# Kernel tuning notes

Hardware: AMD Instinct MI355X
Metric: run time of the kernel (lower is better)

## Reference

```python
import math
import jax, jax.numpy as jnp
from jax import lax

D_MODEL = 2048
BATCH = 4
SEQ = 2048
DEPTH = 1
DEC_BATCH = 128
DEC_SEQ = 4
PAST_LEN = 16384

MIX_WIDTH = D_MODEL
POOL_WIDTH = MIX_WIDTH // 2
SSM_WIDTH = MIX_WIDTH - POOL_WIDTH
POOL_WINDOWS = (2, 4, 8, 16)
N_POOL_GROUPS = len(POOL_WINDOWS)
POOL_GROUP = POOL_WIDTH // N_POOL_GROUPS
POOL_BUF = max(POOL_WINDOWS) - 1
SSM_GROUP = 16
N_SSM_GROUPS = SSM_WIDTH // SSM_GROUP
SSM_STATE = 64
N_MEM = 256
N_XHEADS = 4
XHEAD_DIM = D_MODEL // N_XHEADS
D_FF = -(-8 * D_MODEL // (3 * 256)) * 256
EPS = 1e-6
DT_MIN = 1e-3
DT_MAX = 1e-1


def _normal(k, shape, scale):
    return scale * jax.random.normal(k, shape, jnp.float32)


def _rmsnorm(x, g):
    xf = x.astype(jnp.float32)
    r = lax.rsqrt(jnp.mean(xf * xf, axis=-1, keepdims=True) + EPS)
    return (xf * r * g.astype(jnp.float32)).astype(x.dtype)


def _pool_mixer(u, buf, pos0, w_pool, pool_scale):
    f32 = jnp.float32
    bsz, t, c = u.shape
    z = jnp.concatenate([buf.astype(f32), u.astype(f32)], axis=1)
    cs = jnp.concatenate([jnp.zeros((bsz, 1, c), f32), jnp.cumsum(z, axis=1)], axis=1)
    end = cs[:, POOL_BUF + 1:]
    pos = pos0 + jnp.arange(t)
    means = []
    for g, w in enumerate(POOL_WINDOWS):
        sl = slice(g * POOL_GROUP, (g + 1) * POOL_GROUP)
        start = cs[:, POOL_BUF + 1 - w:POOL_BUF + 1 - w + t, sl]
        cnt = jnp.minimum(pos + 1, w).astype(f32)[None, :, None]
        means.append((end[..., sl] - start) / cnt)
    pooled = (jnp.concatenate(means, axis=-1) - u.astype(f32)).reshape(bsz, t, N_POOL_GROUPS, POOL_GROUP)
    out = jnp.einsum('btgc,gcd->btgd', pooled, w_pool.astype(f32)).reshape(bsz, t, POOL_WIDTH)
    out = out * pool_scale.astype(f32)
    new_buf = z[:, -POOL_BUF:].astype(u.dtype)
    return out.astype(u.dtype), new_buf


def _ssm_combine(e1, e2):
    a1, b1 = e1
    a2, b2 = e2
    return a1 * a2, a2 * b1 + b2


def _s5_mixer(u, h_re, h_im, lam_re, lam_im, log_step, b_re, b_im, c_re, c_im, d_skip, w_glu, b_glu):
    f32 = jnp.float32
    bsz, t, _ = u.shape
    uf = u.astype(f32).reshape(bsz, t, N_SSM_GROUPS, SSM_GROUP)
    lam = lax.complex(lam_re.astype(f32), lam_im.astype(f32))
    delta = jnp.exp(log_step.astype(f32))[:, None]
    a_bar = jnp.exp(lam * delta)
    b_bar = ((a_bar - 1.0) / lam)[..., None] * lax.complex(b_re.astype(f32), b_im.astype(f32))
    bu = jnp.einsum('gpc,btgc->btgp', b_bar, uf.astype(jnp.complex64))
    h0 = lax.complex(h_re.astype(f32), h_im.astype(f32))
    bu = bu.at[:, 0].add(a_bar * h0)
    a = jnp.broadcast_to(a_bar, bu.shape)
    _, s = lax.associative_scan(_ssm_combine, (a, bu), axis=1)
    y = (jnp.einsum('gcp,btgp->btgc', c_re.astype(f32), jnp.real(s))
         - jnp.einsum('gcp,btgp->btgc', c_im.astype(f32), jnp.imag(s)))
    y = (y + d_skip.astype(f32).reshape(N_SSM_GROUPS, SSM_GROUP) * uf).reshape(bsz, t, SSM_WIDTH)
    g = jax.nn.gelu(y)
    out = g * jax.nn.sigmoid(g @ w_glu.astype(f32) + b_glu.astype(f32))
    h_last = s[:, -1]
    return out.astype(u.dtype), jnp.real(h_last).astype(h_re.dtype), jnp.imag(h_last).astype(h_im.dtype)


def _memory_kv(mem, g_mem, w_k, w_v):
    bsz, m, _ = mem.shape
    mn = _rmsnorm(mem, g_mem)
    k = (mn @ w_k).reshape(bsz, m, N_XHEADS, XHEAD_DIM)
    v = (mn @ w_v).reshape(bsz, m, N_XHEADS, XHEAD_DIM)
    return k, v


def _cross_attn(h, mem_k, mem_v, w_q, w_o):
    f32 = jnp.float32
    bsz, t, _ = h.shape
    q = (h @ w_q).reshape(bsz, t, N_XHEADS, XHEAD_DIM)
    sc = jnp.einsum('bthd,bmhd->bhtm', q.astype(f32), mem_k.astype(f32)) * (XHEAD_DIM ** -0.5)
    p = jax.nn.softmax(sc, axis=-1)
    o = jnp.einsum('bhtm,bmhd->bthd', p, mem_v.astype(f32)).astype(h.dtype).reshape(bsz, t, D_MODEL)
    return o @ w_o


def _layer(x, pool_buf, h_re, h_im, mem_k, mem_v, pos0, lw):
    h = _rmsnorm(x, lw['g_mix'])
    p = h @ lw['w_in']
    u_pool, u_ssm = p[..., :POOL_WIDTH], p[..., POOL_WIDTH:]
    pool_out, new_buf = _pool_mixer(u_pool, pool_buf, pos0, lw['w_pool'], lw['pool_scale'])
    ssm_out, new_re, new_im = _s5_mixer(u_ssm, h_re, h_im, lw['lam_re'], lw['lam_im'], lw['log_step'],
                                        lw['b_re'], lw['b_im'], lw['c_re'], lw['c_im'], lw['d'],
                                        lw['w_glu'], lw['b_glu'])
    x = x + jnp.concatenate([pool_out, ssm_out], axis=-1) @ lw['w_out']
    x = x + _cross_attn(_rmsnorm(x, lw['g_cross']), mem_k, mem_v, lw['w_q'], lw['w_o'])
    h = _rmsnorm(x, lw['g_ffn'])
    x = x + (jax.nn.silu(h @ lw['w_gate']) * (h @ lw['w_up'])) @ lw['w_down']
    return x, new_buf, new_re, new_im


def setup_inputs(seed: int = 0) -> dict:
    key = jax.random.key(seed)
    k = jax.random.split(key, 34)
    f32 = jnp.float32
    G, P = N_SSM_GROUPS, SSM_STATE
    lam_im = jnp.broadcast_to(jnp.pi * jnp.arange(P, dtype=f32), (DEPTH, G, P))
    return {
        'x_prompt': _normal(k[0], (BATCH, SEQ, D_MODEL), 1.0),
        'x_sample': _normal(k[1], (DEC_BATCH, DEC_SEQ, D_MODEL), 1.0),
        'mem_prompt': _normal(k[2], (BATCH, N_MEM, D_MODEL), 1.0),
        'state_pool_buf': _normal(k[3], (DEPTH, DEC_BATCH, POOL_BUF, POOL_WIDTH), 1.0),
        'state_ssm_re': _normal(k[4], (DEPTH, DEC_BATCH, G, P), 0.1),
        'state_ssm_im': _normal(k[5], (DEPTH, DEC_BATCH, G, P), 0.1),
        'cache_mem_k': _normal(k[6], (DEPTH, DEC_BATCH, N_MEM, N_XHEADS, XHEAD_DIM), 1.0),
        'cache_mem_v': _normal(k[7], (DEPTH, DEC_BATCH, N_MEM, N_XHEADS, XHEAD_DIM), 1.0),
        'g_mix': 1.0 + _normal(k[8], (DEPTH, D_MODEL), 0.02),
        'w_in': _normal(k[9], (DEPTH, D_MODEL, MIX_WIDTH), D_MODEL ** -0.5),
        'w_pool': _normal(k[10], (DEPTH, N_POOL_GROUPS, POOL_GROUP, POOL_GROUP), POOL_GROUP ** -0.5),
        'pool_scale': 1.0 + _normal(k[11], (DEPTH, POOL_WIDTH), 0.02),
        'ssm_lam_re': -0.5 + _normal(k[12], (DEPTH, G, P), 0.01),
        'ssm_lam_im': lam_im,
        'ssm_log_step': jax.random.uniform(k[13], (DEPTH, G), f32, math.log(DT_MIN), math.log(DT_MAX)),
        'ssm_b_re': _normal(k[14], (DEPTH, G, P, SSM_GROUP), (2 * SSM_GROUP) ** -0.5),
        'ssm_b_im': _normal(k[15], (DEPTH, G, P, SSM_GROUP), (2 * SSM_GROUP) ** -0.5),
        'ssm_c_re': _normal(k[16], (DEPTH, G, SSM_GROUP, P), P ** -0.5),
        'ssm_c_im': _normal(k[17], (DEPTH, G, SSM_GROUP, P), P ** -0.5),
        'ssm_d': _normal(k[18], (DEPTH, SSM_WIDTH), 1.0),
        'w_glu': _normal(k[19], (DEPTH, SSM_WIDTH, SSM_WIDTH), SSM_WIDTH ** -0.5),
        'b_glu': _normal(k[20], (DEPTH, SSM_WIDTH), 0.01),
        'w_out': _normal(k[21], (DEPTH, MIX_WIDTH, D_MODEL), MIX_WIDTH ** -0.5),
        'g_cross': 1.0 + _normal(k[22], (DEPTH, D_MODEL), 0.02),
        'g_mem': 1.0 + _normal(k[23], (DEPTH, D_MODEL), 0.02),
        'w_q': _normal(k[24], (DEPTH, D_MODEL, D_MODEL), D_MODEL ** -0.5),
        'w_k': _normal(k[25], (DEPTH, D_MODEL, D_MODEL), D_MODEL ** -0.5),
        'w_v': _normal(k[26], (DEPTH, D_MODEL, D_MODEL), D_MODEL ** -0.5),
        'w_o': _normal(k[27], (DEPTH, D_MODEL, D_MODEL), D_MODEL ** -0.5),
        'g_ffn': 1.0 + _normal(k[28], (DEPTH, D_MODEL), 0.02),
        'w_gate': _normal(k[29], (DEPTH, D_MODEL, D_FF), D_MODEL ** -0.5),
        'w_up': _normal(k[30], (DEPTH, D_MODEL, D_FF), D_MODEL ** -0.5),
        'w_down': _normal(k[31], (DEPTH, D_FF, D_MODEL), D_FF ** -0.5),
        'g_final': 1.0 + _normal(k[32], (D_MODEL,), 0.02),
    }


def reference(x_prompt, x_sample, mem_prompt, state_pool_buf, state_ssm_re, state_ssm_im,
              cache_mem_k, cache_mem_v, g_mix, w_in, w_pool, pool_scale, ssm_lam_re, ssm_lam_im,
              ssm_log_step, ssm_b_re, ssm_b_im, ssm_c_re, ssm_c_im, ssm_d, w_glu, b_glu, w_out,
              g_cross, g_mem, w_q, w_k, w_v, w_o, g_ffn, w_gate, w_up, w_down, g_final):
    bsz = x_prompt.shape[0]
    yp, ys = x_prompt, x_sample
    pb_p, re_p, im_p, mk_p, mv_p, pb_s, re_s, im_s = [], [], [], [], [], [], [], []
    for l in range(DEPTH):
        lw = {
            'g_mix': g_mix[l], 'w_in': w_in[l], 'w_pool': w_pool[l], 'pool_scale': pool_scale[l],
            'lam_re': ssm_lam_re[l], 'lam_im': ssm_lam_im[l], 'log_step': ssm_log_step[l],
            'b_re': ssm_b_re[l], 'b_im': ssm_b_im[l], 'c_re': ssm_c_re[l], 'c_im': ssm_c_im[l],
            'd': ssm_d[l], 'w_glu': w_glu[l], 'b_glu': b_glu[l], 'w_out': w_out[l],
            'g_cross': g_cross[l], 'w_q': w_q[l], 'w_o': w_o[l],
            'g_ffn': g_ffn[l], 'w_gate': w_gate[l], 'w_up': w_up[l], 'w_down': w_down[l],
        }
        mk, mv = _memory_kv(mem_prompt, g_mem[l], w_k[l], w_v[l])
        zero_buf = jnp.zeros((bsz, POOL_BUF, POOL_WIDTH), x_prompt.dtype)
        zero_h = jnp.zeros((bsz, N_SSM_GROUPS, SSM_STATE), state_ssm_re.dtype)
        yp, nb, nr, ni = _layer(yp, zero_buf, zero_h, zero_h, mk, mv, 0, lw)
        pb_p.append(nb); re_p.append(nr); im_p.append(ni); mk_p.append(mk); mv_p.append(mv)
        ys, nb, nr, ni = _layer(ys, state_pool_buf[l], state_ssm_re[l], state_ssm_im[l],
                                cache_mem_k[l], cache_mem_v[l], PAST_LEN, lw)
        pb_s.append(nb); re_s.append(nr); im_s.append(ni)
    y_prompt = _rmsnorm(yp, g_final)
    y_sample = _rmsnorm(ys, g_final)
    return (y_prompt, y_sample, jnp.stack(pb_p), jnp.stack(re_p), jnp.stack(im_p), jnp.stack(mk_p),
            jnp.stack(mv_p), jnp.stack(pb_s), jnp.stack(re_s), jnp.stack(im_s))
```

## Files before the change

### kernel.hip

```cpp
#include <hip/hip_runtime.h>
#include <hip/hip_cooperative_groups.h>
#include <cstdio>
#include <cstdint>
namespace cg = cooperative_groups;

#define LAS __attribute__((address_space(3)))
typedef unsigned short bf16_t;
typedef short bf16x8 __attribute__((ext_vector_type(8)));
typedef float f32x4 __attribute__((ext_vector_type(4)));
typedef float f32x16 __attribute__((ext_vector_type(16)));
typedef unsigned u32x4 __attribute__((ext_vector_type(4)));
typedef unsigned u32x2 __attribute__((ext_vector_type(2)));

constexpr int D = 2048, SEQ = 2048, NB = 4, MP = NB * SEQ, DB = 128, DS = 4, MS = DB * DS, M = MP + MS;
constexpr int PW = 1024, NG = 64, NMEM = 256, NH = 4, HD = 512, FF = 5632, PBUF = 15;
constexpr float EPS = 1e-6f;

constexpr size_t OUT_Y = 0;
constexpr size_t OUT_PBP = (size_t)M * D;
constexpr size_t OUT_REP = OUT_PBP + (size_t)NB * PBUF * PW;
constexpr size_t OUT_IMP = OUT_REP + (size_t)NB * NG * 64;
constexpr size_t OUT_MK = OUT_IMP + (size_t)NB * NG * 64;
constexpr size_t OUT_MV = OUT_MK + (size_t)NB * NMEM * D;
constexpr size_t OUT_PBS = OUT_MV + (size_t)NB * NMEM * D;
// ... 518 lines not shown
                const float inv = __builtin_amdgcn_rcpf((sv[0] + sv[1]) + (sv[2] + sv[3]));
#pragma unroll
                for (int bj = 0; bj < 2; ++bj) {
                    const int col = bj * 128 + wc * 32 + 8 * fq;
                    st_bf16x8(PR + ((size_t)u.job * SEQ + u.pm * 256 + r) * 256 + col, acc[ai][bj][m][0] * inv, acc[ai][bj][m][1] * inv);
                }
            }
        LDS_WAIT(); __builtin_amdgcn_s_barrier(); asm volatile("" ::: "memory");
    }
};
}
using pg8::Unit;

enum { I_XP = 0, I_XS = 1, I_MEM = 2, I_PBUF = 3, I_SRE = 4, I_SIM = 5, I_CK = 6, I_CV = 7, I_GMIX = 8, I_WIN = 9, I_WPOOL = 10, I_PSCALE = 11,
       I_LRE = 12, I_LIM = 13, I_LSTEP = 14, I_BRE = 15, I_BIM = 16, I_CRE = 17, I_CIM = 18, I_SSMD = 19, I_WGLU = 20, I_BGLU = 21, I_WOUT = 22,
       I_GCROSS = 23, I_GMEM = 24, I_WQ = 25, I_WK = 26, I_WV = 27, I_WO = 28, I_GFFN = 29, I_WGATE = 30, I_WUP = 31, I_WDOWN = 32, I_GFINAL = 33 };
struct Args {
    const float* in[34];
    float* out; unsigned char* ws;
};

struct CvItem { const float* src; bf16_t* dst; const float* gk; float sc; int N, ldt; };
__device__ __forceinline__ void cv_load(const CvItem& it, f32x4 (&v)[8], float (&g)[8], int lane) {
#pragma unroll
    for (int i = 0; i < 8; ++i) { const int kk = (lane >> 3) + 8 * i; v[i] = *(const f32x4*)(it.src + (size_t)kk * it.N + 4 * (lane & 7)); g[i] = it.gk ? it.gk[kk] : 1.0f; }
}
__device__ __forceinline__ void cv_finish(const CvItem& it, const f32x4 (&v)[8], const float (&g)[8], LAS float* scr, int lane) {
#pragma unroll
    for (int i = 0; i < 8; ++i) { const int kk = (lane >> 3) + 8 * i; const float m = g[i] * it.sc; LAS float* d = scr + kk * 33 + 4 * (lane & 7);
        d[0] = v[i][0] * m; d[1] = v[i][1] * m; d[2] = v[i][2] * m; d[3] = v[i][3] * m; }
    LDS_WAIT(); __builtin_amdgcn_wave_barrier();
    const int c = lane & 7;
#pragma unroll
    for (int j = 0; j < 4; ++j) { const int n = (lane >> 3) + 8 * j; const LAS float* q = scr + (8 * c) * 33 + n;
        u32x4 o; o.x = cvt_pk_bf16(q[0 * 33], q[1 * 33]); o.y = cvt_pk_bf16(q[2 * 33], q[3 * 33]); o.z = cvt_pk_bf16(q[4 * 33], q[5 * 33]); o.w = cvt_pk_bf16(q[6 * 33], q[7 * 33]);
        *(u32x4*)(it.dst + (size_t)n * it.ldt + 8 * c) = o; }
    LDS_WAIT(); __builtin_amdgcn_wave_barrier();
}
__device__ __forceinline__ void rms_row_to_bf16(const float* xrow, const float* g, bf16_t* orow, int lane) {
    const f32x4* xr = (const f32x4*)xrow + lane; const f32x4* gr = (const f32x4*)g + lane;
    f32x4 v[8]; float s = 0.f;
#pragma unroll
    for (int j = 0; j < 8; ++j) { v[j] = xr[64 * j]; s += (v[j][0] * v[j][0] + v[j][1] * v[j][1]) + (v[j][2] * v[j][2] + v[j][3] * v[j][3]); }
    const float rstd = rsqrtf(wave_sum(s) * (1.0f / D) + EPS);
    u32x2* o8 = (u32x2*)orow + lane;
#pragma unroll
    for (int j = 0; j < 8; ++j) { const f32x4 gg = gr[64 * j]; u32x2 w; w.x = cvt_pk_bf16(v[j][0] * rstd * gg[0], v[j][1] * rstd * gg[1]); w.y = cvt_pk_bf16(v[j][2] * rstd * gg[2], v[j][3] * rstd * gg[3]); o8[64 * j] = w; }
}
__device__ __forceinline__ void cmul(float ar, float ai, float br, float bi, float& cr, float& ci) { cr = ar * br - ai * bi; ci = ar * bi + ai * br; }

__device__ __forceinline__ void ssm_chan(const float* lam_re, const float* lam_im, float delta, int g, int ch, float& ar, float& ai, float& kr, float& ki) {
    const float lr = lam_re[g * 64 + ch], li = lam_im[g * 64 + ch];
    const float mag = expf(lr * delta);
    double rev = (double)li * (double)delta * 0.15915494309189535; rev -= __builtin_rint(rev);
    const float rv = (float)rev;
    ar = mag * __builtin_amdgcn_cosf(rv); ai = mag * __builtin_amdgcn_sinf(rv);
    const float nr = ar - 1.0f, ni = ai, den = 1.0f / (lr * lr + li * li);
    kr = (nr * lr + ni * li) * den; ki = (ni * lr - nr * li) * den;
}

__device__ __forceinline__ void ssm_tables(const Args& A, int g, int lane) {
    const float* lam_re = A.in[I_LRE]; const float* lam_im = A.in[I_LIM]; const float* log_step = A.in[I_LSTEP];
    const float* b_re = A.in[I_BRE]; const float* b_im = A.in[I_BIM]; const float* c_re = A.in[I_CRE]; const float* c_im = A.in[I_CIM];
    float* ABAR = (float*)(A.ws + O_ABAR); bf16_t* BB = (bf16_t*)(A.ws + O_BB); bf16_t* CM = (bf16_t*)(A.ws + O_CM);
    const float delta = expf(log_step[g]);
    {
        float ar, ai, kr, ki; ssm_chan(lam_re, lam_im, delta, g, lane, ar, ai, kr, ki);
        float pr = ar, pi = ai;
#pragma unroll
        for (int s = 0; s < 7; ++s) { float tr, ti; cmul(pr, pi, pr, pi, tr, ti); pr = tr; pi = ti; }
        *(f32x4*)(ABAR + ((size_t)g * 64 + lane) * 4) = (f32x4){ar, ai, pr, pi};
    }
    {
        const int j = lane & 31, hi = lane >> 5;
#pragma unroll
        for (int half = 0; half < 2; ++half) {
            const int ch = j + 32 * half; float ar, ai, kr, ki; ssm_chan(lam_re, lam_im, delta, g, ch, ar, ai, kr, ki);
            float vr[8], vi[8];
#pragma unroll
            for (int i = 0; i < 8; ++i) { const int c = 8 * hi + i; const float br = b_re[((size_t)g * 64 + ch) * 16 + c], bi = b_im[((size_t)g * 64 + ch) * 16 + c]; cmul(kr, ki, br, bi, vr[i], vi[i]); }
            u32x4 wr_, wi_;
            wr_.x = cvt_pk_bf16(vr[0], vr[1]); wr_.y = cvt_pk_bf16(vr[2], vr[3]); wr_.z = cvt_pk_bf16(vr[4], vr[5]); wr_.w = cvt_pk_bf16(vr[6], vr[7]);
            wi_.x = cvt_pk_bf16(vi[0], vi[1]); wi_.y = cvt_pk_bf16(vi[2], vi[3]); wi_.z = cvt_pk_bf16(vi[4], vi[5]); wi_.w = cvt_pk_bf16(vi[6], vi[7]);
            *(u32x4*)(BB + (((size_t)g * 4 + half) * 64 + lane) * 8) = wr_;
            *(u32x4*)(BB + (((size_t)g * 4 + 2 + half) * 64 + lane) * 8) = wi_;
        }
    }
    {
        const int c = lane & 15, fq = lane >> 4;
#pragma unroll
        for (int ks = 0; ks < 4; ++ks) {
            float v[8];
#pragma unroll
            for (int i = 0; i < 8; ++i) { const int k = 32 * ks + 8 * fq + i, jj = k >> 2, sel = k & 3, ch = jj + 32 * (sel >> 1);
                v[i] = (sel & 1) ? -c_im[((size_t)g * 16 + c) * 64 + ch] : c_re[((size_t)g * 16 + c) * 64 + ch]; }
            u32x4 w; w.x = cvt_pk_bf16(v[0], v[1]); w.y = cvt_pk_bf16(v[2], v[3]); w.z = cvt_pk_bf16(v[4], v[5]); w.w = cvt_pk_bf16(v[6], v[7]);
            *(u32x4*)(CM + (((size_t)g * 4 + ks) * 64 + lane) * 8) = w;
        }
    }
}

constexpr int I_SQ = (D / 64) * (D / 32);
constexpr int I_POOL = 4 * (256 / 64) * (256 / 32);
constexpr int I_GLU = (1024 / 64) * (1024 / 32);
constexpr int I_FF = (D / 64) * (FF / 32);
constexpr int I_DN = (FF / 64) * (D / 32);
constexpr int NITEMS = 6 * I_SQ + I_POOL + I_GLU + 2 * I_FF + I_DN, NEARLY = 3 * I_SQ;
__device__ __forceinline__ CvItem cv_decode(const Args& A, int r) {
    unsigned char* ws = A.ws; CvItem it; it.gk = nullptr; it.sc = 1.f;
    const float* W; bf16_t* WT; int N, ldt, k0, n0, row0; const float* gkb = nullptr;
    if (r < 6 * I_SQ) {
        const int mtx = r / I_SQ; r -= mtx * I_SQ; const int kb = r / (D / 32), nb = r % (D / 32);
        N = D; ldt = D; k0 = 64 * kb; n0 = 32 * nb; row0 = n0;
        switch (mtx) {
            case 0: W = A.in[I_WIN]; WT = (bf16_t*)(ws + O_WIN); break;
            case 1: W = A.in[I_WK]; WT = (bf16_t*)(ws + O_WKV); break;
            case 2: W = A.in[I_WV]; WT = (bf16_t*)(ws + O_WKV); row0 += D; break;
            case 3: W = A.in[I_WOUT]; WT = (bf16_t*)(ws + O_WOUT); break;
            case 4: W = A.in[I_WQ]; WT = (bf16_t*)(ws + O_WQ); gkb = A.in[I_GCROSS]; it.sc = 0.04419417382415922f; break;
            default: W = A.in[I_WO]; WT = (bf16_t*)(ws + O_WO); break;
        }
    } else if ((r -= 6 * I_SQ) < I_POOL) {
        const int gg = r / 32, q = r % 32, kb = q / 8, nb = q % 8;
        W = A.in[I_WPOOL] + (size_t)gg * 65536; WT = (bf16_t*)(ws + O_WPOOL); N = 256; ldt = 256; k0 = 64 * kb; n0 = 32 * nb; row0 = gg * 256 + n0;
    } else if ((r -= I_POOL) < I_GLU) {
        const int kb = r / 32, nb = r % 32; W = A.in[I_WGLU]; WT = (bf16_t*)(ws + O_WGLU); N = 1024; ldt = 1024; k0 = 64 * kb; n0 = 32 * nb; row0 = n0;
    } else if ((r -= I_GLU) < 2 * I_FF) {
        const int up = r / I_FF; r -= up * I_FF; const int kb = r / (FF / 32), nb = r % (FF / 32);
        W = up ? A.in[I_WUP] : A.in[I_WGATE]; WT = (bf16_t*)(ws + O_WGU); N = FF; ldt = D; k0 = 64 * kb; n0 = 32 * nb; row0 = (n0 >> 7) * 256 + up * 128 + (n0 & 127); gkb = A.in[I_GFFN];
    } else {
        r -= 2 * I_FF; const int kb = r / (D / 32), nb = r % (D / 32);
        W = A.in[I_WDOWN]; WT = (bf16_t*)(ws + O_WDN); N = D; ldt = FF; k0 = 64 * kb; n0 = 32 * nb; row0 = n0;
    }
    it.src = W + (size_t)k0 * N + n0; it.dst = WT + (size_t)row0 * ldt + k0; it.gk = gkb ? gkb + k0 : nullptr; it.N = N; it.ldt = ldt;
    return it;
}
__device__ __forceinline__ void convert_weights(const Args& A, LAS unsigned char* lds, int lo, int hi, int gw, int NGW, const int wv) {
    const int tid = opaque_tid(wv), lane = tid & 63, wave = __builtin_amdgcn_readfirstlane(tid >> 6);
    LAS float* scr = (LAS float*)(lds + wave * 16384);
    if (gw < 0) return;
    int it = lo + gw; if (it >= hi) return;
    CvItem cur = cv_decode(A, it); f32x4 va[8]; float ga[8]; cv_load(cur, va, ga, lane);
    for (;;) {
        const int nit = it + NGW; const bool hn = nit < hi;
        CvItem nx = cur; f32x4 vb[8]; float gb[8];
        if (hn) { nx = cv_decode(A, nit); cv_load(nx, vb, gb, lane); }
        cv_finish(cur, va, ga, scr, lane);
        if (!hn) break;
        cur = nx; it = nit;
#pragma unroll
        for (int i = 0; i < 8; ++i) { va[i] = vb[i]; ga[i] = gb[i]; }
    }
}
__device__ __forceinline__ void phase0_rest(const Args& A, int G, const int wv) {
    const int tid = opaque_tid(wv), lane = tid & 63, wave = __builtin_amdgcn_readfirstlane(tid >> 6);
    const int gw = blockIdx.x * 8 + wave, NGW = G * 8;
    unsigned char* ws = A.ws;
    for (int m = gw; m < M + 1024; m += NGW) {
        if (m < MP) rms_row_to_bf16(A.in[I_XP] + (size_t)m * D, A.in[I_GMIX], (bf16_t*)(ws + O_HMIX) + (size_t)m * D, lane);
        else if (m < M) rms_row_to_bf16(A.in[I_XS] + (size_t)(m - MP) * D, A.in[I_GMIX], (bf16_t*)(ws + O_HMIX) + (size_t)m * D, lane);
        else rms_row_to_bf16(A.in[I_MEM] + (size_t)(m - M) * D, A.in[I_GMEM], (bf16_t*)(ws + O_MN) + (size_t)(m - M) * D, lane);
    }
    for (int g = gw; g < NG; g += NGW) ssm_tables(A, g, lane);
    {
        const f32x4* src = (const f32x4*)A.in[I_PBUF]; f32x4* dst = (f32x4*)(A.out + OUT_PBS);
        const int total = DB * 11 * (PW / 4);
        for (int i = blockIdx.x * 512 + tid; i < total; i += G * 512) { const int b = i / (11 * 256), r = i % (11 * 256); dst[(size_t)b * (15 * 256) + r] = src[(size_t)b * (15 * 256) + 4 * 256 + r]; }
    }
}

__device__ __forceinline__ void acc8(float (&s)[8], u32x4 w) {
    s[0] += bf_lo(w.x); s[1] += bf_hi(w.x); s[2] += bf_lo(w.y); s[3] += bf_hi(w.y); s[4] += bf_lo(w.z); s[5] += bf_hi(w.z); s[6] += bf_lo(w.w); s[7] += bf_hi(w.w);
}
template <int W>
__device__ __forceinline__ void pooled_prompt_item(const bf16_t* P, bf16_t* PO, int row0, int col) {
    const int t0 = row0 & (SEQ - 1);
    u32x4 z[W + 7];
#pragma unroll
    for (int i = 0; i < W + 7; ++i) {
        const int t = t0 - (W - 1) + i;
        z[i] = (u32x4){0u, 0u, 0u, 0u};
        if (t >= 0) z[i] = *(const u32x4*)(P + (size_t)(row0 - (W - 1) + i) * D + col);
    }
    float s[8] = {0.f, 0.f, 0.f, 0.f, 0.f, 0.f, 0.f, 0.f};
#pragma unroll
    for (int i = 0; i < W - 1; ++i) acc8(s, z[i]);
#pragma unroll
    for (int o = 0; o < 8; ++o) {
        const u32x4 uw = z[o + W - 1];
        acc8(s, uw);
        const int n = (t0 + o + 1 < W) ? t0 + o + 1 : W; const float ic = 1.0f / (float)n;
        u32x4 ow;
        ow.x = cvt_pk_bf16(s[0] * ic - bf_lo(uw.x), s[1] * ic - bf_hi(uw.x)); ow.y = cvt_pk_bf16(s[2] * ic - bf_lo(uw.y), s[3] * ic - bf_hi(uw.y));
        ow.z = cvt_pk_bf16(s[4] * ic - bf_lo(uw.z), s[5] * ic - bf_hi(uw.z)); ow.w = cvt_pk_bf16(s[6] * ic - bf_lo(uw.w), s[7] * ic - bf_hi(uw.w));
        *(u32x4*)(PO + (size_t)(row0 + o) * 1024 + col) = ow;
        const u32x4 zo = z[o];
        s[0] -= bf_lo(zo.x); s[1] -= bf_hi(zo.x); s[2] -= bf_lo(zo.y); s[3] -= bf_hi(zo.y); s[4] -= bf_lo(zo.z); s[5] -= bf_hi(zo.z); s[6] -= bf_lo(zo.w); s[7] -= bf_hi(zo.w);
    }
}
template <int W>
__device__ __forceinline__ void pooled_sample_item(const bf16_t* P, bf16_t* PO, const float* sbuf, int b, int col) {
    float h[W - 1][8];
#pragma unroll
    for (int i = 0; i < W - 1; ++i) { const float* q = sbuf + ((size_t)b * PBUF + (PBUF - (W - 1) + i)) * PW + col; const f32x4 a = *(const f32x4*)q, c = *(const f32x4*)(q + 4);
        h[i][0] = a[0]; h[i][1] = a[1]; h[i][2] = a[2]; h[i][3] = a[3]; h[i][4] = c[0]; h[i][5] = c[1]; h[i][6] = c[2]; h[i][7] = c[3]; }
    u32x4 z[4];
#pragma unroll
    for (int t = 0; t < 4; ++t) z[t] = *(const u32x4*)(P + ((size_t)MP + b * 4 + t) * D + col);
    float s[8] = {0.f, 0.f, 0.f, 0.f, 0.f, 0.f, 0.f, 0.f};
#pragma unroll
    for (int i = 0; i < W - 1; ++i)
#pragma unroll
        for (int j = 0; j < 8; ++j) s[j] += h[i][j];
    const float ic = 1.0f / (float)W;
#pragma unroll
    for (int t = 0; t < 4; ++t) {
        const u32x4 uw = z[t];
        acc8(s, uw);
        u32x4 o;
        o.x = cvt_pk_bf16(s[0] * ic - bf_lo(uw.x), s[1] * ic - bf_hi(uw.x)); o.y = cvt_pk_bf16(s[2] * ic - bf_lo(uw.y), s[3] * ic - bf_hi(uw.y));
        o.z = cvt_pk_bf16(s[4] * ic - bf_lo(uw.z), s[5] * ic - bf_hi(uw.z)); o.w = cvt_pk_bf16(s[6] * ic - bf_lo(uw.w), s[7] * ic - bf_hi(uw.w));
        *(u32x4*)(PO + ((size_t)MP + b * 4 + t) * 1024 + col) = o;
        if (t < W - 1) {
#pragma unroll
            for (int j = 0; j < 8; ++j) s[j] -= h[t < W - 1 ? t : 0][j];
        } else {
            const u32x4 zo = z[t - (W - 1) >= 0 ? t - (W - 1) : 0];
            s[0] -= bf_lo(zo.x); s[1] -= bf_hi(zo.x); s[2] -= bf_lo(zo.y); s[3] -= bf_hi(zo.y); s[4] -= bf_lo(zo.z); s[5] -= bf_hi(zo.z); s[6] -= bf_lo(zo.w); s[7] -= bf_hi(zo.w);
        }
    }
}
__device__ __forceinline__ void pooled_phase(const Args& A, int G, const int wv) {
    const bf16_t* P = (const bf16_t*)(A.ws + O_P); bf16_t* PO = (bf16_t*)(A.ws + O_POOLED); const float* sbuf = A.in[I_PBUF];
    const int tid0 = blockIdx.x * 512 + opaque_tid(wv);
    for (int it = tid0; it < 4 * 1024 * 32; it += G * 512) {
        const int g = it >> 15, rb = (it >> 5) & 1023, col = g * 256 + (it & 31) * 8, row0 = rb * 8;
        if (g == 0) pooled_prompt_item<2>(P, PO, row0, col); else if (g == 1) pooled_prompt_item<4>(P, PO, row0, col);
        else if (g == 2) pooled_prompt_item<8>(P, PO, row0, col); else pooled_prompt_item<16>(P, PO, row0, col);
    }
    for (int it = tid0; it < 4 * DB * 32; it += G * 512) {
        const int g = it >> 12, b = (it >> 5) & (DB - 1), col = g * 256 + (it & 31) * 8;
        if (g == 0) pooled_sample_item<2>(P, PO, sbuf, b, col); else if (g == 1) pooled_sample_item<4>(P, PO, sbuf, b, col);
        else if (g == 2) pooled_sample_item<8>(P, PO, sbuf, b, col); else pooled_sample_item<16>(P, PO, sbuf, b, col);
    }
}

struct SsmCtx {
    bf16x8 BB[4], CMf[4];
    float a[4];
    float dsk[4];
    float s[4];
};
template <int MODE>
__device__ __forceinline__ void ssm_sub(SsmCtx& cx, const bf16_t* P, bf16_t* Gout, int g, const bf16x8 af  ,
                                        const size_t (&yrow)[2]  , LAS unsigned char* tile, int lane,
                                        const float* h_re, const float* h_im, float* o_re, float* o_im, int sbatch0  ) {
    const int j = lane & 31, hi = lane >> 5, fr = lane & 15, fq = lane >> 4;
    u32x2 uwp[2] = {(u32x2){0u, 0u}, (u32x2){0u, 0u}};
    if (MODE != 0) { uwp[0] = *(const u32x2*)(P + yrow[0] * D + 1024 + 16 * g + 4 * fq); uwp[1] = *(const u32x2*)(P + yrow[1] * D + 1024 + 16 * g + 4 * fq); }
    const f32x16 z = {0.f, 0.f, 0.f, 0.f, 0.f, 0.f, 0.f, 0.f, 0.f, 0.f, 0.f, 0.f, 0.f, 0.f, 0.f, 0.f};
    const f32x16 r0 = __builtin_amdgcn_mfma_f32_32x32x16_bf16(af, cx.BB[0], z, 0, 0, 0);
    const f32x16 r1 = __builtin_amdgcn_mfma_f32_32x32x16_bf16(af, cx.BB[1], z, 0, 0, 0);
    const f32x16 i0 = __builtin_amdgcn_mfma_f32_32x32x16_bf16(af, cx.BB[2], z, 0, 0, 0);
    const f32x16 i1 = __builtin_amdgcn_mfma_f32_32x32x16_bf16(af, cx.BB[3], z, 0, 0, 0);
    float sr0 = cx.s[0], si0 = cx.s[1], sr1 = cx.s[2], si1 = cx.s[3];
    const float ar0 = cx.a[0], ai0 = cx.a[1], ar1 = cx.a[2], ai1 = cx.a[3];
#pragma unroll
    for (int r = 0; r < 16; ++r) {
        if (MODE == 2 && (r & 3) == 0) {
            const size_t o = ((size_t)(sbatch0 + (r >> 2)) * NG + g) * 64 + j;
            sr0 = h_re[o]; si0 = h_im[o]; sr1 = h_re[o + 32]; si1 = h_im[o + 32];
        }
        const float nr0 = fmaf(ar0, sr0, fmaf(-ai0, si0, r0[r])), ni0 = fmaf(ar0, si0, fmaf(ai0, sr0, i0[r]));
        const float nr1 = fmaf(ar1, sr1, fmaf(-ai1, si1, r1[r])), ni1 = fmaf(ar1, si1, fmaf(ai1, sr1, i1[r]));
        sr0 = nr0; si0 = ni0; sr1 = nr1; si1 = ni1;
        if (MODE != 0) { u32x2 w; w.x = cvt_pk_bf16(sr0, si0); w.y = cvt_pk_bf16(sr1, si1); *(LAS u32x2*)(tile + (16 * hi + r) * 272 + 8 * j) = w; }
        if (MODE == 2 && (r & 3) == 3) {
            const size_t o = ((size_t)(sbatch0 + (r >> 2)) * NG + g) * 64 + j;
            o_re[o] = sr0; o_im[o] = si0; o_re[o + 32] = sr1; o_im[o + 32] = si1;
        }
    }
    cx.s[0] = sr0; cx.s[1] = si0; cx.s[2] = sr1; cx.s[3] = si1;
    if (MODE != 0) {
        LDS_WAIT(); __builtin_amdgcn_wave_barrier();
#pragma unroll
        for (int tg = 0; tg < 2; ++tg) {
            f32x4 y = {0.f, 0.f, 0.f, 0.f};
#pragma unroll
            for (int ks = 0; ks < 4; ++ks) {
                const bf16x8 sf = *(const LAS bf16x8*)(tile + (16 * tg + fr) * 272 + (32 * ks + 8 * fq) * 2);
                y = __builtin_amdgcn_mfma_f32_16x16x32_bf16(cx.CMf[ks], sf, y, 0, 0, 0);
            }
            const u32x2 uw = uwp[tg];
            const float y0 = gelu_tanh(y[0] + cx.dsk[0] * bf_lo(uw.x)), y1 = gelu_tanh(y[1] + cx.dsk[1] * bf_hi(uw.x));
            const float y2 = gelu_tanh(y[2] + cx.dsk[2] * bf_lo(uw.y)), y3 = gelu_tanh(y[3] + cx.dsk[3] * bf_hi(uw.y));
            u32x2 o; o.x = cvt_pk_bf16(y0, y1); o.y = cvt_pk_bf16(y2, y3);
            *(u32x2*)(Gout + yrow[tg] * 1024 + 16 * g + 4 * fq) = o;
        }
    }
}

__device__ __forceinline__ void ssm_load_ctx(SsmCtx& cx, const Args& A, int g, int lane) {
    const bf16_t* BB = (const bf16_t*)(A.ws + O_BB); const bf16_t* CM = (const bf16_t*)(A.ws + O_CM); const float* ABAR = (const float*)(A.ws + O_ABAR);
    const int j = lane & 31, fq = lane >> 4;
#pragma unroll
    for (int i = 0; i < 4; ++i) { cx.BB[i] = *(const bf16x8*)(BB + (((size_t)g * 4 + i) * 64 + lane) * 8); cx.CMf[i] = *(const bf16x8*)(CM + (((size_t)g * 4 + i) * 64 + lane) * 8); }
    const f32x4 a0 = *(const f32x4*)(ABAR + ((size_t)g * 64 + j) * 4), a1 = *(const f32x4*)(ABAR + ((size_t)g * 64 + j + 32) * 4);
    cx.a[0] = a0[0]; cx.a[1] = a0[1]; cx.a[2] = a1[0]; cx.a[3] = a1[1];
    const f32x4 dv = *(const f32x4*)(A.in[I_SSMD] + 16 * g + 4 * fq);
    cx.dsk[0] = dv[0]; cx.dsk[1] = dv[1]; cx.dsk[2] = dv[2]; cx.dsk[3] = dv[3];
}

__device__ __forceinline__ void ssm_phase(const Args& A, LAS unsigned char* lds, int G, const int wv) {
    const int tid = opaque_tid(wv), lane = tid & 63, w = __builtin_amdgcn_readfirstlane(tid >> 6);
    const int j = lane & 31, hi = lane >> 5, fr = lane & 15;
    const bf16_t* P = (const bf16_t*)(A.ws + O_P); bf16_t* Gout = (bf16_t*)(A.ws + O_G);
    const float* ABAR = (const float*)(A.ws + O_ABAR);
    LAS unsigned char* tile = lds + w * 8704;
    LAS f32x4* EL = (LAS f32x4*)(lds + 8 * 8704);
    const int arow_i = lane & 31, own = (arow_i >> 2) & 1, rloc = 4 * (arow_i >> 3) + (arow_i & 3);
    for (int un = blockIdx.x; un < NB * NG; un += G) {
        const int b = un >> 6, g = un & 63;
        SsmCtx cx; ssm_load_ctx(cx, A, g, lane);
        const f32x4 p0 = *(const f32x4*)(ABAR + ((size_t)g * 64 + j) * 4), p1 = *(const f32x4*)(ABAR + ((size_t)g * 64 + j + 32) * 4);
        const size_t rowb = (size_t)b * SEQ;
        size_t yrow[2];
        cx.s[0] = cx.s[1] = cx.s[2] = cx.s[3] = 0.f;
        const bf16_t* abase = P + (rowb + (2 * w + own) * 128 + rloc) * D + 1024 + 16 * g + 8 * hi;
        bf16x8 af = *(const bf16x8*)abase;
        for (int k = 0; k < 8; ++k) {
            const bf16x8 afn = *(const bf16x8*)(abase + (size_t)(16 * ((k + 1) & 7)) * D);
            yrow[0] = 0; yrow[1] = 0;
            ssm_sub<0>(cx, P, Gout, g, af, yrow, tile, lane, nullptr, nullptr, nullptr, nullptr, 0);
            af = afn;
        }
        EL[(2 * w + hi) * 32 + j] = (f32x4){cx.s[0], cx.s[1], cx.s[2], cx.s[3]};
        LDS_WAIT(); __syncthreads();
        {
            float sr0 = 0.f, si0 = 0.f, sr1 = 0.f, si1 = 0.f; const int wk = 2 * w + hi;
            for (int q = 0; q < 15; ++q) {
                if (q < wk) { const f32x4 e = EL[q * 32 + j]; float tr, ti;
                    cmul(p0[2], p0[3], sr0, si0, tr, ti); sr0 = tr + e[0]; si0 = ti + e[1];
                    cmul(p1[2], p1[3], sr1, si1, tr, ti); sr1 = tr + e[2]; si1 = ti + e[3]; }
            }
            cx.s[0] = sr0; cx.s[1] = si0; cx.s[2] = sr1; cx.s[3] = si1;
        }
        for (int k = 0; k < 8; ++k) {
            const bf16x8 afn = *(const bf16x8*)(abase + (size_t)(16 * ((k + 1) & 7)) * D);
            yrow[0] = rowb + (2 * w) * 128 + 16 * k + fr; yrow[1] = rowb + (2 * w + 1) * 128 + 16 * k + fr;
            ssm_sub<1>(cx, P, Gout, g, af, yrow, tile, lane, nullptr, nullptr, nullptr, nullptr, 0);
            af = afn;
        }
        if (w == 7 && hi == 1) {
            const size_t o = ((size_t)b * NG + g) * 64 + j;
            A.out[OUT_REP + o] = cx.s[0]; A.out[OUT_IMP + o] = cx.s[1]; A.out[OUT_REP + o + 32] = cx.s[2]; A.out[OUT_IMP + o + 32] = cx.s[3];
        }
        LDS_WAIT(); __syncthreads();
    }
    for (int un = (int)blockIdx.x; un < 2 * NG; un += G) {
        const int g = un >> 1, bh = un & 1;
        SsmCtx cx; ssm_load_ctx(cx, A, g, lane);
        cx.s[0] = cx.s[1] = cx.s[2] = cx.s[3] = 0.f;
        const int bbase = bh * 64 + w * 8;
        const size_t arow = (size_t)MP + (size_t)(bbase + own * 4 + (arow_i >> 3)) * 4 + (arow_i & 3);
        size_t yrow[2];
        yrow[0] = (size_t)MP + (size_t)(bbase + (fr >> 2)) * 4 + (fr & 3); yrow[1] = (size_t)MP + (size_t)(bbase + 4 + (fr >> 2)) * 4 + (fr & 3);
        const bf16x8 af = *(const bf16x8*)(P + arow * D + 1024 + 16 * g + 8 * hi);
        ssm_sub<2>(cx, P, Gout, g, af, yrow, tile, lane, A.in[I_SRE], A.in[I_SIM], A.out + OUT_RES, A.out + OUT_IMS, bbase + hi * 4);
    }
}

template <int WPU>
__device__ __forceinline__ void sample_attn_units(const Args& A, LAS unsigned char* lds, int su0, const int wv) {
    constexpr int KPW = 256 / WPU, NB = KPW / 8, NKG = KPW / 16;
    const int tid = opaque_tid(wv), lane = tid & 63, w = __builtin_amdgcn_readfirstlane(tid >> 6), fr = lane & 15, fq = lane >> 4;
    const int su = su0 + (WPU == 4 ? (w >> 2) : 0), b = su >> 2, h = su & 3, kq = (WPU == 4) ? (w & 3) : w;
    const bf16_t* Q = (const bf16_t*)(A.ws + O_Q); bf16_t* ATT = (bf16_t*)(A.ws + O_ATT);
    const float* Kc = A.in[I_CK] + (((size_t)b * NMEM + KPW * kq) * NH + h) * HD;
    const float* Vc = A.in[I_CV] + (((size_t)b * NMEM + KPW * kq) * NH + h) * HD;
    LAS bf16_t* QSw = (LAS bf16_t*)(lds + w * 4096);
    LAS float* PLw = (LAS float*)(lds + 32768 + w * 1024);
    LAS float* ML = (LAS float*)(lds + 40960);
    LAS float* RED = (LAS float*)(lds + 49152);
#pragma unroll
    for (int t = 0; t < 4; ++t) *(LAS u32x4*)(QSw + t * 512 + lane * 8) = *(const u32x4*)(Q + ((size_t)MP + b * 4 + t) * D + h * HD + lane * 8);
    f32x4 ra[16], rb[16];
#define KLOAD(dst, bi) do { const float* kp_ = Kc + (size_t)(16 * ((bi) >> 1) + fr) * (NH * HD) + 4 * fq + 256 * ((bi) & 1); \
        _Pragma("unroll") for (int i = 0; i < 8; ++i) { dst[2 * i] = *(const f32x4*)(kp_ + 32 * i); dst[2 * i + 1] = *(const f32x4*)(kp_ + 32 * i + 16); } } while (0)
#define KUSE(src, bi) do { _Pragma("unroll") for (int i = 0; i < 8; ++i) { const int kd = 8 * ((bi) & 1) + i; const f32x4 k0 = src[2 * i], k1 = src[2 * i + 1]; \
        u32x4 kw; kw.x = cvt_pk_bf16(k0[0], k0[1]); kw.y = cvt_pk_bf16(k0[2], k0[3]); kw.z = cvt_pk_bf16(k1[0], k1[1]); kw.w = cvt_pk_bf16(k1[2], k1[3]); \
        u32x4 qw = {0u, 0u, 0u, 0u}; \
        if (fr < 4) { const u32x2 qa = *(const LAS u32x2*)(QSw + fr * 512 + 32 * kd + 4 * fq), qb = *(const LAS u32x2*)(QSw + fr * 512 + 32 * kd + 16 + 4 * fq); qw.x = qa.x; qw.y = qa.y; qw.z = qb.x; qw.w = qb.y; } \
        sc[(bi) >> 1] = __builtin_amdgcn_mfma_f32_16x16x32_bf16(__builtin_bit_cast(bf16x8, kw), __builtin_bit_cast(bf16x8, qw), sc[(bi) >> 1], 0, 0, 0); } } while (0)
#define VLOAD(dst, vb) do { const float* vp_ = Vc + (size_t)(8 * (vb)) * (NH * HD) + 4 * lane; \
        _Pragma("unroll") for (int k = 0; k < 8; ++k) { dst[2 * k] = __builtin_nontemporal_load((const f32x4*)(vp_ + (size_t)k * (NH * HD))); dst[2 * k + 1] = __builtin_nontemporal_load((const f32x4*)(vp_ + (size_t)k * (NH * HD) + 256)); } } while (0)
#define VUSE(src, vb) do { _Pragma("unroll") for (int k = 0; k < 8; ++k) { const f32x4 p = *(const LAS f32x4*)(PLw + (8 * (vb) + k) * 4); \
        _Pragma("unroll") for (int t = 0; t < 4; ++t) { o[t][0] += src[2 * k] * p[t]; o[t][1] += src[2 * k + 1] * p[t]; } } } while (0)
#define SB() __builtin_amdgcn_sched_barrier(0)
    KLOAD(ra, 0); KLOAD(rb, 1);
    LDS_WAIT(); __builtin_amdgcn_wave_barrier();
    f32x4 sc[NKG];
#pragma unroll
    for (int i = 0; i < NKG; ++i) sc[i] = (f32x4){0.f, 0.f, 0.f, 0.f};
    SB(); KUSE(ra, 0); SB(); KLOAD(ra, 2); SB(); KUSE(rb, 1); SB(); KLOAD(rb, 3); SB();
    if constexpr (NB == 8) {
        KUSE(ra, 2); SB(); KLOAD(ra, 4); SB(); KUSE(rb, 3); SB(); KLOAD(rb, 5); SB();
        KUSE(ra, 4); SB(); KLOAD(ra, 6); SB(); KUSE(rb, 5); SB(); KLOAD(rb, 7); SB();
        KUSE(ra, 6); SB(); VLOAD(ra, 0); SB(); KUSE(rb, 7); SB(); VLOAD(rb, 1); SB();
    } else {
        KUSE(ra, 2); SB(); VLOAD(ra, 0); SB(); KUSE(rb, 3); SB(); VLOAD(rb, 1); SB();
    }
    float mt = -3.0e38f;
#pragma unroll
    for (int kg = 0; kg < NKG; ++kg) mt = fmaxf(mt, fmaxf(fmaxf(sc[kg][0], sc[kg][1]), fmaxf(sc[kg][2], sc[kg][3])));
    mt = fmaxf(mt, __shfl_xor(mt, 16)); mt = fmaxf(mt, __shfl_xor(mt, 32));
    float lt = 0.f;
#pragma unroll
    for (int kg = 0; kg < NKG; ++kg)
#pragma unroll
        for (int r = 0; r < 4; ++r) { const float e = __expf(sc[kg][r] - mt); lt += e; if (fr < 4) PLw[(16 * kg + 4 * fq + r) * 4 + fr] = e; }
    lt += __shfl_xor(lt, 16); lt += __shfl_xor(lt, 32);
    if (fr < 4 && fq == 0) { ML[(w * 4 + fr) * 2] = mt; ML[(w * 4 + fr) * 2 + 1] = lt; }
    LDS_WAIT(); __builtin_amdgcn_wave_barrier();
    f32x4 o[4][2];
#pragma unroll
    for (int t = 0; t < 4; ++t) { o[t][0] = (f32x4){0.f, 0.f, 0.f, 0.f}; o[t][1] = (f32x4){0.f, 0.f, 0.f, 0.f}; }
    SB(); VUSE(ra, 0); SB(); VLOAD(ra, 2); SB(); VUSE(rb, 1); SB(); VLOAD(rb, 3); SB();
    if constexpr (NB == 8) {
        VUSE(ra, 2); SB(); VLOAD(ra, 4); SB(); VUSE(rb, 3); SB(); VLOAD(rb, 5); SB();
        VUSE(ra, 4); SB(); VLOAD(ra, 6); SB(); VUSE(rb, 5); SB(); VLOAD(rb, 7); SB();
        VUSE(ra, 6); SB(); VUSE(rb, 7);
    } else {
        VUSE(ra, 2); SB(); VUSE(rb, 3);
    }
#undef KLOAD
#undef KUSE
#undef VLOAD
#undef VUSE
#undef SB
#pragma unroll
    for (int t = 0; t < 4; ++t) { *(LAS f32x4*)(RED + (w * 4 + t) * 512 + 4 * lane) = o[t][0]; *(LAS f32x4*)(RED + (w * 4 + t) * 512 + 256 + 4 * lane) = o[t][1]; }
    LDS_WAIT(); __syncthreads();
    if constexpr (WPU == 4) {
        const int uh = tid >> 8, t = (tid >> 6) & 3, c = (tid & 63) * 8;
        float m4[4], l4[4], Mx = -3.0e38f;
#pragma unroll
        for (int q = 0; q < 4; ++q) { m4[q] = ML[((uh * 4 + q) * 4 + t) * 2]; l4[q] = ML[((uh * 4 + q) * 4 + t) * 2 + 1]; Mx = fmaxf(Mx, m4[q]); }
        f32x4 s0 = {0.f, 0.f, 0.f, 0.f}, s1 = {0.f, 0.f, 0.f, 0.f}; float L = 0.f;
#pragma unroll
        for (int q = 0; q < 4; ++q) { const float f = __expf(m4[q] - Mx); L += l4[q] * f;
            s0 += *(const LAS f32x4*)(RED + ((uh * 4 + q) * 4 + t) * 512 + c) * f; s1 += *(const LAS f32x4*)(RED + ((uh * 4 + q) * 4 + t) * 512 + c + 4) * f; }
        const float iv = 1.0f / L; const int su2 = su0 + uh, b2 = su2 >> 2, h2 = su2 & 3;
        pg8::st_bf16x8(ATT + ((size_t)MP + b2 * 4 + t) * D + h2 * HD + c, s0 * iv, s1 * iv);
    } else {
        const int t = tid >> 7, c = (tid & 127) * 4;
        float m8[8], l8[8], Mx = -3.0e38f;
#pragma unroll
        for (int q = 0; q < 8; ++q) { m8[q] = ML[(q * 4 + t) * 2]; l8[q] = ML[(q * 4 + t) * 2 + 1]; Mx = fmaxf(Mx, m8[q]); }
        f32x4 s0 = {0.f, 0.f, 0.f, 0.f}; float L = 0.f;
#pragma unroll
        for (int q = 0; q < 8; ++q) { const float f = __expf(m8[q] - Mx); L += l8[q] * f; s0 += *(const LAS f32x4*)(RED + (q * 4 + t) * 512 + c) * f; }
        const float iv = 1.0f / L; const int b2 = su0 >> 2, h2 = su0 & 3;
        pg8::st_bf16x4(ATT + ((size_t)MP + b2 * 4 + t) * D + h2 * HD + c, s0 * iv);
    }
    LDS_WAIT(); __syncthreads();
}

constexpr int MTP = MP / 256;
struct SchedGrid {
    int G, c, nM, nN; const char* A; const char* B; size_t ta, tb; const char* Sb; size_t ts;
    __device__ __forceinline__ bool next(int i, Unit& u) const {
        const int L = i * G + c; if (L >= nM * nN) return false;
        u.pm = L % nM; u.pn = L / nM; u.job = 0; u.a = A + (size_t)u.pm * ta; u.b = B + (size_t)u.pn * tb; u.s = Sb + (size_t)u.pm * ts; u.srow = MP + 16 * u.pm; return true;
    }
};
struct Sched1 {
    int G, c; const char* hmix; const char* win; const char* mn; const char* wkv;
    __device__ __forceinline__ bool next(int i, Unit& u) const {
        int L = i * G + c;
        if (L < MTP * 8) { u.job = 0; u.pm = L % MTP; u.pn = L / MTP; u.a = hmix + (size_t)u.pm * 256 * D * 2; u.b = win + (size_t)u.pn * 256 * D * 2;
            u.s = hmix + ((size_t)MP + 16 * u.pm) * D * 2; u.srow = MP + 16 * u.pm; return true; }
        L -= MTP * 8;
        if (L < 64) { u.job = 1; u.pm = L & 3; u.pn = L >> 2; u.a = mn + (size_t)u.pm * 256 * D * 2; u.b = wkv + (size_t)u.pn * 256 * D * 2; u.s = u.a; u.srow = -1; return true; }
        return false;
    }
};
struct SchedGU {
    int G, c; const char* A; const char* B;
    __device__ __forceinline__ bool next(int i, Unit& u) const {
        const int L = i * G + c;
        if (L < MTP * 44) { u.pm = L % MTP; u.pn = L / MTP; }
        else if (L < (MTP + 2) * 44) { const int r = L - MTP * 44; u.pm = MTP + (r & 1); u.pn = r >> 1; }
        else return false;
        u.job = 0; u.a = A + (size_t)u.pm * 256 * D * 2; u.b = B + (size_t)u.pn * 256 * D * 2; u.s = u.a; u.srow = -1; return true;
    }
};
struct SchedPool {
    int G, c; const char* pooled; const char* wp;
    __device__ __forceinline__ bool next(int i, Unit& u) const {
        const int L = i * G + c; if (L >= MTP * 4) return false;
        u.job = 0; u.pm = L % MTP; u.pn = L / MTP; u.a = pooled + ((size_t)u.pm * 256 * 1024 + u.pn * 256) * 2; u.b = wp + (size_t)u.pn * 256 * 256 * 2;
        u.s = pooled + (((size_t)MP + 16 * u.pm) * 1024 + u.pn * 256) * 2; u.srow = MP + 16 * u.pm; return true;
    }
};
struct SchedScores {
    int c; const char* Q; const char* KB;
    __device__ __forceinline__ bool next(int i, Unit& u) const {
        if (i > 0 || c >= 128) return false;
        const int bh = c >> 3, qb = c & 7, b = bh >> 2, h = bh & 3;
        u.job = bh; u.pm = qb; u.pn = 0; u.a = Q + (((size_t)b * SEQ + qb * 256) * D + h * HD) * 2; u.b = KB + ((size_t)b * NMEM * D + h * HD) * 2; u.s = u.a; u.srow = -1; return true;
    }
};
// ... 245 lines not shown
```

Baseline: 1.148 ms.

## Prefetch RMSNorm rows, hoist SSM state loads, shift sample SSM units to later blocks

Rewrites the phase-0 RMSNorm loop as a software pipeline that loads the next row's eight vectors while the current row is reduced and written. This hides global-load latency. In the sample SSM path, the four initial-state loads are issued before the MFMAs instead of inside the serial recurrence. When the grid has 256 blocks, the sample SSM units are moved to the upper half of the blocks so they do not pile onto blocks already running prompt scans. The cost is more registers for the prefetch buffers and the hoisted states.

Result: no change. 1.139 ms (-0.8%).

```diff
diff --git a/kernel.hip b/kernel.hip
--- a/kernel.hip
+++ b/kernel.hip
@@ -694,14 +694,38 @@
         for (int i = 0; i < 8; ++i) { va[i] = vb[i]; ga[i] = gb[i]; }
     }
 }
+__device__ __forceinline__ const float* p0_src(const Args& A, int m) { return m < MP ? A.in[I_XP] + (size_t)m * D : (m < M ? A.in[I_XS] + (size_t)(m - MP) * D : A.in[I_MEM] + (size_t)(m - M) * D); }
 __device__ __forceinline__ void phase0_rest(const Args& A, int G, const int wv) {
     const int tid = opaque_tid(wv), lane = tid & 63, wave = __builtin_amdgcn_readfirstlane(tid >> 6);
     const int gw = blockIdx.x * 8 + wave, NGW = G * 8;
     unsigned char* ws = A.ws;
-    for (int m = gw; m < M + 1024; m += NGW) {
-        if (m < MP) rms_row_to_bf16(A.in[I_XP] + (size_t)m * D, A.in[I_GMIX], (bf16_t*)(ws + O_HMIX) + (size_t)m * D, lane);
-        else if (m < M) rms_row_to_bf16(A.in[I_XS] + (size_t)(m - MP) * D, A.in[I_GMIX], (bf16_t*)(ws + O_HMIX) + (size_t)m * D, lane);
-        else rms_row_to_bf16(A.in[I_MEM] + (size_t)(m - M) * D, A.in[I_GMEM], (bf16_t*)(ws + O_MN) + (size_t)(m - M) * D, lane);
+    {
+        int m = gw;
+        if (m < M + 1024) {
+            f32x4 v[8];
+            { const f32x4* xr = (const f32x4*)p0_src(A, m) + lane;
+#pragma unroll
+              for (int jj = 0; jj < 8; ++jj) v[jj] = xr[64 * jj]; }
+            for (;;) {
+                const int nm = m + NGW; const bool hn = nm < M + 1024;
+                f32x4 nv[8];
+                if (hn) { const f32x4* xr = (const f32x4*)p0_src(A, nm) + lane;
+#pragma unroll
+                    for (int jj = 0; jj < 8; ++jj) nv[jj] = xr[64 * jj]; }
+                float sq = 0.f;
+#pragma unroll
+                for (int jj = 0; jj < 8; ++jj) sq += (v[jj][0] * v[jj][0] + v[jj][1] * v[jj][1]) + (v[jj][2] * v[jj][2] + v[jj][3] * v[jj][3]);
+                const float rstd = rsqrtf(wave_sum(sq) * (1.0f / D) + EPS);
+                const f32x4* gr = (const f32x4*)(m < M ? A.in[I_GMIX] : A.in[I_GMEM]) + lane;
+                u32x2* o8 = (u32x2*)(m < M ? (bf16_t*)(ws + O_HMIX) + (size_t)m * D : (bf16_t*)(ws + O_MN) + (size_t)(m - M) * D) + lane;
+#pragma unroll
+                for (int jj = 0; jj < 8; ++jj) { const f32x4 gg = gr[64 * jj]; u32x2 wq; wq.x = cvt_pk_bf16(v[jj][0] * rstd * gg[0], v[jj][1] * rstd * gg[1]); wq.y = cvt_pk_bf16(v[jj][2] * rstd * gg[2], v[jj][3] * rstd * gg[3]); o8[64 * jj] = wq; }
+                if (!hn) break;
+#pragma unroll
+                for (int jj = 0; jj < 8; ++jj) v[jj] = nv[jj];
+                m = nm;
+            }
+        }
     }
     for (int g = gw; g < NG; g += NGW) ssm_tables(A, g, lane);
     {
@@ -800,6 +824,11 @@
     const int j = lane & 31, hi = lane >> 5, fr = lane & 15, fq = lane >> 4;
     u32x2 uwp[2] = {(u32x2){0u, 0u}, (u32x2){0u, 0u}};
     if (MODE != 0) { uwp[0] = *(const u32x2*)(P + yrow[0] * D + 1024 + 16 * g + 4 * fq); uwp[1] = *(const u32x2*)(P + yrow[1] * D + 1024 + 16 * g + 4 * fq); }
+    float hs[4][4];
+    if (MODE == 2) {
+#pragma unroll
+        for (int q = 0; q < 4; ++q) { const size_t o = ((size_t)(sbatch0 + q) * NG + g) * 64 + j; hs[q][0] = h_re[o]; hs[q][1] = h_im[o]; hs[q][2] = h_re[o + 32]; hs[q][3] = h_im[o + 32]; }
+    }
     const f32x16 z = {0.f, 0.f, 0.f, 0.f, 0.f, 0.f, 0.f, 0.f, 0.f, 0.f, 0.f, 0.f, 0.f, 0.f, 0.f, 0.f};
     const f32x16 r0 = __builtin_amdgcn_mfma_f32_32x32x16_bf16(af, cx.BB[0], z, 0, 0, 0);
     const f32x16 r1 = __builtin_amdgcn_mfma_f32_32x32x16_bf16(af, cx.BB[1], z, 0, 0, 0);
@@ -809,10 +838,7 @@
     const float ar0 = cx.a[0], ai0 = cx.a[1], ar1 = cx.a[2], ai1 = cx.a[3];
 #pragma unroll
     for (int r = 0; r < 16; ++r) {
-        if (MODE == 2 && (r & 3) == 0) {
-            const size_t o = ((size_t)(sbatch0 + (r >> 2)) * NG + g) * 64 + j;
-            sr0 = h_re[o]; si0 = h_im[o]; sr1 = h_re[o + 32]; si1 = h_im[o + 32];
-        }
+        if (MODE == 2 && (r & 3) == 0) { sr0 = hs[r >> 2][0]; si0 = hs[r >> 2][1]; sr1 = hs[r >> 2][2]; si1 = hs[r >> 2][3]; }
         const float nr0 = fmaf(ar0, sr0, fmaf(-ai0, si0, r0[r])), ni0 = fmaf(ar0, si0, fmaf(ai0, sr0, i0[r]));
         const float nr1 = fmaf(ar1, sr1, fmaf(-ai1, si1, r1[r])), ni1 = fmaf(ar1, si1, fmaf(ai1, sr1, i1[r]));
         sr0 = nr0; si0 = ni0; sr1 = nr1; si1 = ni1;
@@ -899,7 +925,8 @@
         }
         LDS_WAIT(); __syncthreads();
     }
-    for (int un = (int)blockIdx.x; un < 2 * NG; un += G) {
+    for (int un = (G == 256) ? (int)blockIdx.x - 128 : (int)blockIdx.x; un < 2 * NG; un += G) {
+        if (un < 0) continue;
         const int g = un >> 1, bh = un & 1;
         SsmCtx cx; ssm_load_ctx(cx, A, g, lane);
         cx.s[0] = cx.s[1] = cx.s[2] = cx.s[3] = 0.f;
```
